# Optimization experiments

Measured on AMD Instinct MI355X. Metric: run time of the kernel, lower is better.

## Reference

```python
import math
import jax, jax.numpy as jnp
from jax import lax

D_MODEL = 2048
BATCH = 2
SEQ = 16384
DEPTH = 4
DEC_BATCH = 8
DEC_SEQ = 4096

GDN_HEADS = 8
GDN_DK = 128
GDN_DV = 128
GDN_CONV = 3
GDN_CHUNK = 64
GDN_WIDTH = GDN_HEADS * GDN_DV
GDN_CONV_CH = 2 * GDN_HEADS * GDN_DK + GDN_HEADS * GDN_DV
SWA_HEADS = 8
SWA_KV_HEADS = 2
SWA_DH = 128
SWA_WINDOW = 128
SWA_BLOCK = 128
SWA_WIDTH = SWA_HEADS * SWA_DH
DIFF_HEADS = 8
DIFF_DH = 64
DIFF_DV = 2 * DIFF_DH
DIFF_WIDTH = DIFF_HEADS * DIFF_DV
DIFF_QBLOCK = 128
N_BRANCH = 3
BRANCH_WIDTH = GDN_WIDTH
NORM_EPS = 1e-6

IN_SIZES = (
    GDN_CONV_CH,
    GDN_WIDTH,
    2 * GDN_HEADS,
    2 * GDN_HEADS,
    SWA_HEADS * SWA_DH,
    2 * SWA_KV_HEADS * SWA_DH,
    SWA_WIDTH,
    2 * DIFF_HEADS * DIFF_DH,
    2 * DIFF_HEADS * DIFF_DH,
    DIFF_WIDTH,
    DIFF_WIDTH,
    N_BRANCH * D_MODEL,
)
IN_WIDTH = sum(IN_SIZES)


def rms_norm(x, gain):
    xf = x.astype(jnp.float32)
    y = xf * lax.rsqrt(jnp.mean(xf * xf, axis=-1, keepdims=True) + NORM_EPS)
    return (y * gain.astype(jnp.float32)).astype(x.dtype)


def l2_normalize(x):
    return x * lax.rsqrt(jnp.sum(x * x, axis=-1, keepdims=True) + NORM_EPS)


def alibi_slopes(n_heads):
    return jnp.asarray([2.0 ** (-8.0 * (h + 1) / n_heads) for h in range(n_heads)], jnp.float32)


def split_columns(a, sizes):
    idx, acc = [], 0
    for s in sizes[:-1]:
        acc += s
        idx.append(acc)
    return jnp.split(a, idx, axis=-1)


def centred_depthwise_conv(x, w):
    k = w.shape[0]
    pad = k // 2
    t = x.shape[1]
    xp = jnp.pad(x, ((0, 0), (pad, pad), (0, 0)))
    return sum(xp[:, j:j + t] * w[j] for j in range(k))


def gated_delta_chunked(q, k, v, g, beta):
    b, t, h, dk = q.shape
    dv = v.shape[-1]
    c = GDN_CHUNK
    n = t // c

    def chunks(a):
        return jnp.moveaxis(a.reshape((b, n, c, h) + a.shape[3:]), 3, 1)

    q, k, v, g, beta = chunks(q), chunks(k), chunks(v), chunks(g), chunks(beta)
    gc = jnp.cumsum(g, axis=-1)
    idx = jnp.arange(c)
    incl = idx[:, None] >= idx[None, :]
    strict = idx[:, None] > idx[None, :]
    decay = jnp.exp(jnp.where(incl, gc[..., :, None] - gc[..., None, :], -jnp.inf))
    kb = k * beta[..., None]
    low = jnp.einsum('bhncd,bhnsd->bhncs', kb, k) * decay * strict
    m = low + jnp.eye(c, dtype=jnp.float32)
    rhs = jnp.concatenate([v * beta[..., None], kb * jnp.exp(gc)[..., None]], axis=-1)
    sol = lax.linalg.triangular_solve(m, rhs, left_side=True, lower=True, unit_diagonal=True)
    u, w = sol[..., :dv], sol[..., dv:]
    qk = jnp.einsum('bhncd,bhnsd->bhncs', q, k) * decay
    q_dec = q * jnp.exp(gc)[..., None]
    g_last = gc[..., -1]
    k_dec = k * jnp.exp(g_last[..., None] - gc)[..., None]

    def step(s, xs):
        q_n, w_n, u_n, qk_n, k_n, gl_n = xs
        v_new = u_n - jnp.einsum('bhcd,bhde->bhce', w_n, s)
        o = jnp.einsum('bhcd,bhde->bhce', q_n, s) + jnp.einsum('bhcs,bhse->bhce', qk_n, v_new)
        s = s * jnp.exp(gl_n)[..., None, None] + jnp.einsum('bhcd,bhce->bhde', k_n, v_new)
        return s, o

    xs = tuple(jnp.moveaxis(a, 2, 0) for a in (q_dec, w, u, qk, k_dec, g_last))
    s0 = jnp.zeros((b, h, dk, dv), jnp.float32)
    _, o = lax.scan(step, s0, xs)
    o = jnp.moveaxis(o, 0, 2)
    return jnp.moveaxis(o, 1, 3).reshape(b, t, h, dv)


def gdn_mixer(qkv, z, beta_raw, a_raw, conv_w, a_log, dt_bias, norm_gain):
    b, t, _ = qkv.shape
    f32 = jnp.float32
    qkv = jax.nn.silu(centred_depthwise_conv(qkv, conv_w)).astype(f32)
    q, k, v = jnp.split(qkv, [GDN_HEADS * GDN_DK, 2 * GDN_HEADS * GDN_DK], axis=-1)
    q = l2_normalize(q.reshape(b, t, GDN_HEADS, GDN_DK)) * (GDN_DK ** -0.5)
    k = l2_normalize(k.reshape(b, t, GDN_HEADS, GDN_DK))
    v = v.reshape(b, t, GDN_HEADS, GDN_DV)
    beta = jax.nn.sigmoid(beta_raw.astype(f32)).reshape(b, t, 2, GDN_HEADS)
    g = -jnp.exp(a_log.astype(f32)) * jax.nn.softplus(a_raw.astype(f32).reshape(b, t, 2, GDN_HEADS) + dt_bias.astype(f32))
    o_fwd = gated_delta_chunked(q, k, v, g[:, :, 0], beta[:, :, 0])
    flip = lambda a: jnp.flip(a, axis=1)
    o_bwd = flip(gated_delta_chunked(flip(q), flip(k), flip(v), flip(g[:, :, 1]), flip(beta[:, :, 1])))
    o = rms_norm(o_fwd + o_bwd, norm_gain).astype(z.dtype)
    return o.reshape(b, t, GDN_WIDTH) * jax.nn.silu(z)


def swa_mixer(q, kv, z, q_gain, k_gain, sink):
    b, t, _ = q.shape
    h, kvh, dh, blk = SWA_HEADS, SWA_KV_HEADS, SWA_DH, SWA_BLOCK
    grp = h // kvh
    nb = t // blk
    q = rms_norm(q.reshape(b, t, h, dh), q_gain)
    k, v = jnp.split(kv, 2, axis=-1)
    k = rms_norm(k.reshape(b, t, kvh, dh), k_gain)
    v = v.reshape(b, t, kvh, dh)

    def neighbourhood(a):
        ap = jnp.pad(a, ((0, 0), (blk, blk), (0, 0), (0, 0)))
        parts = [ap[:, j * blk:j * blk + t].reshape(b, nb, blk, kvh, dh) for j in range(3)]
        return jnp.concatenate(parts, axis=2)

    kb, vb = neighbourhood(k), neighbourhood(v)
    qb = q.reshape(b, nb, blk, kvh, grp, dh)
    s = jnp.einsum('bnqkgd,bnskd->bnkgqs', qb, kb).astype(jnp.float32) * (dh ** -0.5)
    qi = jnp.arange(blk)
    si = jnp.arange(3 * blk)
    rel = si[None, :] - blk - qi[:, None]
    k_pos = jnp.arange(nb)[:, None] * blk - blk + si[None, :]
    valid = (jnp.abs(rel) <= SWA_WINDOW)[None] & ((k_pos >= 0) & (k_pos < t))[:, None, :]
    slopes = alibi_slopes(h).reshape(kvh, grp)
    s = s - slopes[:, :, None, None] * jnp.abs(rel).astype(jnp.float32)
    s = jnp.where(valid[:, None, None], s, -jnp.inf)
    sink_l = sink.astype(jnp.float32).reshape(kvh, grp)[:, :, None, None]
    mx = jnp.maximum(jnp.max(s, axis=-1, keepdims=True), sink_l)
    p = jnp.exp(s - mx)
    p = p / (jnp.sum(p, axis=-1, keepdims=True) + jnp.exp(sink_l - mx))
    o = jnp.einsum('bnkgqs,bnskd->bnqkgd', p.astype(v.dtype), vb)
    return o.reshape(b, t, SWA_WIDTH) * jax.nn.silu(z)


def diff_mixer(q, k, v, z, q_gain, k_gain, lam, norm_gain, lambda_init):
    b, t, _ = q.shape
    h, d, qbk = DIFF_HEADS, DIFF_DH, DIFF_QBLOCK
    nq = t // qbk
    q = rms_norm(q.reshape(b, t, h, 2, d), q_gain)
    k = rms_norm(k.reshape(b, t, h, 2, d), k_gain)
    v = v.reshape(b, t, h, DIFF_DV)
    lf = lam.astype(jnp.float32)
    lmbda = jnp.exp(jnp.sum(lf[0] * lf[1])) - jnp.exp(jnp.sum(lf[2] * lf[3])) + lambda_init
    slopes = alibi_slopes(h)
    k_pos = jnp.arange(t)
    qb = jnp.moveaxis(q.reshape(b, nq, qbk, h, 2, d), 1, 0)

    def block(args):
        q_blk, start = args
        s = jnp.einsum('bqhmd,bshmd->bhmqs', q_blk, k).astype(jnp.float32) * (d ** -0.5)
        q_pos = start + jnp.arange(qbk)
        dist = jnp.abs(q_pos[:, None] - k_pos[None, :]).astype(jnp.float32)
        s = s - slopes[:, None, None, None] * dist
        p = jax.nn.softmax(s, axis=-1)
        a = p[:, :, 0] - lmbda * p[:, :, 1]
        return jnp.einsum('bhqs,bshe->bqhe', a.astype(v.dtype), v)

    o = lax.map(block, (qb, jnp.arange(nq) * qbk))
    o = jnp.moveaxis(o, 0, 1).reshape(b, t, h, DIFF_DV)
    o = rms_norm(o, norm_gain) * (1.0 - lambda_init)
    return o.reshape(b, t, DIFF_WIDTH) * jax.nn.silu(z)


def encoder_layer(x, layer_idx, norm_gain, w_in, conv_w, gdn_a_log, gdn_dt_bias, gdn_norm_gain,
                  swa_q_gain, swa_k_gain, swa_sink, diff_q_gain, diff_k_gain, diff_lambda,
                  diff_norm_gain, w_branch, w_out):
    b, t, _ = x.shape
    hn = rms_norm(x, norm_gain)
    proj = hn @ w_in
    (g_qkv, g_z, g_beta, g_a, s_q, s_kv, s_z, d_q, d_k, d_v, d_z, merge) = split_columns(proj, IN_SIZES)
    y_a = gdn_mixer(g_qkv, g_z, g_beta, g_a, conv_w, gdn_a_log, gdn_dt_bias, gdn_norm_gain)
    y_b = swa_mixer(s_q, s_kv, s_z, swa_q_gain, swa_k_gain, swa_sink)
    lambda_init = 0.8 - 0.6 * math.exp(-0.3 * layer_idx)
    y_c = diff_mixer(d_q, d_k, d_v, d_z, diff_q_gain, diff_k_gain, diff_lambda, diff_norm_gain, lambda_init)
    branches = jnp.stack([y_a, y_b, y_c], axis=2)
    widened = jnp.einsum('btnc,ncd->btnd', branches, w_branch)
    gates = jax.nn.sigmoid(merge.reshape(b, t, N_BRANCH, D_MODEL))
    merged = jnp.sum(gates * widened, axis=2)
    return x + merged @ w_out


def run_trunk(x, norm_gain, w_in, conv_w, gdn_a_log, gdn_dt_bias, gdn_norm_gain, swa_q_gain,
              swa_k_gain, swa_sink, diff_q_gain, diff_k_gain, diff_lambda, diff_norm_gain, w_branch, w_out):
    for l in range(DEPTH):
        x = encoder_layer(x, l, norm_gain[l], w_in[l], conv_w[l], gdn_a_log[l], gdn_dt_bias[l],
                          gdn_norm_gain[l], swa_q_gain[l], swa_k_gain[l], swa_sink[l], diff_q_gain[l],
                          diff_k_gain[l], diff_lambda[l], diff_norm_gain[l], w_branch[l], w_out[l])
    return x


def setup_inputs(seed: int = 0) -> dict:
    key = jax.random.key(seed)
    ks = jax.random.split(key, 20)
    f32 = jnp.float32
    nrm = lambda k, shape: jax.random.normal(k, shape, f32)
    x_prompt = nrm(ks[0], (BATCH, SEQ, D_MODEL))
    x_sample = nrm(ks[1], (DEC_BATCH, DEC_SEQ, D_MODEL))
    norm_gain = 1.0 + 0.02 * nrm(ks[2], (DEPTH, D_MODEL))
    w_in = nrm(ks[3], (DEPTH, D_MODEL, IN_WIDTH)) * (D_MODEL ** -0.5)
    conv_w = nrm(ks[4], (DEPTH, GDN_CONV, GDN_CONV_CH)) * (GDN_CONV ** -0.5)
    gdn_a_log = jnp.log(jax.random.uniform(ks[5], (DEPTH, 2, GDN_HEADS), f32, 1.0, 16.0))
    dt = jnp.exp(jax.random.uniform(ks[6], (DEPTH, 2, GDN_HEADS), f32, math.log(1e-3), math.log(1e-1)))
    gdn_dt_bias = dt + jnp.log(-jnp.expm1(-dt))
    gdn_norm_gain = 1.0 + 0.02 * nrm(ks[7], (DEPTH, GDN_DV))
    swa_q_gain = 1.0 + 0.02 * nrm(ks[8], (DEPTH, SWA_DH))
    swa_k_gain = 1.0 + 0.02 * nrm(ks[9], (DEPTH, SWA_DH))
    swa_sink = 0.5 * nrm(ks[10], (DEPTH, SWA_HEADS))
    diff_q_gain = 1.0 + 0.02 * nrm(ks[11], (DEPTH, DIFF_DH))
    diff_k_gain = 1.0 + 0.02 * nrm(ks[12], (DEPTH, DIFF_DH))
    diff_lambda = 0.1 * nrm(ks[13], (DEPTH, 4, DIFF_DH))
    diff_norm_gain = 1.0 + 0.02 * nrm(ks[14], (DEPTH, DIFF_DV))
    w_branch = nrm(ks[15], (DEPTH, N_BRANCH, BRANCH_WIDTH, D_MODEL)) * (BRANCH_WIDTH ** -0.5)
    w_out = nrm(ks[16], (DEPTH, D_MODEL, D_MODEL)) * ((2.0 * DEPTH * D_MODEL) ** -0.5)
# ... rest of the reference not shown
```

## Files before the change

### kernel.hip

```cpp
#include <hip/hip_runtime.h>
#include <cstdio>
#include <cstdint>
namespace pg8 {
#define PG8_LAS __attribute__((address_space(3)))
typedef unsigned short bf16_t;
typedef short bf16x8 __attribute__((ext_vector_type(8)));
typedef float f32x4 __attribute__((ext_vector_type(4)));
typedef unsigned u32x4 __attribute__((ext_vector_type(4)));
constexpr int BM = 256, BK = 64, HALF = 128, HTB = HALF * BK * 2  , STAGE_BYTES = 8 * HTB, NXCD = 8, WGM = 8;

__host__ __device__ __forceinline__ int lds_byte(int r, int c) { const int st = (r >> 4) * 2 + (c >> 5), rr = r & 15, cc = c & 31, ob = rr * 64 + cc * 2; return st * 1024 + (ob ^ (((ob >> 9) & 1) << 5)); }
__host__ __device__ __forceinline__ void stage_rc(int b, int& R, int& C) { const int st = b / 1024, sb = b % 1024, swz = sb ^ (((sb >> 9) & 1) << 5); R = (st >> 1) * 16 + swz / 64; C = (st & 1) * 32 + (swz % 64) / 2; }
__host__ __device__ __forceinline__ int perm32(int rho) { const int n = rho >> 4, i = rho & 15; return 8 * (i >> 2) + 4 * n + (i & 3); }

struct Unit { int pm, pn; };
struct Gemm { const bf16_t* A; const bf16_t* Bt; int M, N, K; };

struct StaticOrder {
    int nM, nN, nwg, G, c;
    __host__ __device__ void init(int M, int N, int G_, int c_) { nM = M / BM; nN = N / BM; nwg = nM * nN; G = G_; c = c_; }
    __host__ __device__ bool next(int i, Unit& u) const {
        const long L = (long)i * G + c; if (L >= nwg) return false;
        int wgid = (int)L; { const int q = nwg / NXCD, r = nwg % NXCD, xcd = wgid % NXCD, off = wgid / NXCD; wgid = (xcd < r ? xcd * (q + 1) : r * (q + 1) + (xcd - r) * q) + off; }
        const int nig = WGM * nN, gid = wgid / nig, fm = gid * WGM, gsz = (nM - fm) < WGM ? (nM - fm) : WGM;
// ... 11 lines not shown
__device__ __forceinline__ float bflo(unsigned w) { return __uint_as_float(w << 16); }
__device__ __forceinline__ float bfhi(unsigned w) { return __uint_as_float(w & 0xffff0000u); }

struct EpiProj {
    static constexpr bool PERM = true, AFTER_DRAIN = false;
    bf16_t* O; int ldc; int sig_lo, sig_hi; const float* rowss; float inv_d, eps;
    __device__ __forceinline__ void operator()(const f32x4 (&acc)[2][2][4][2], const Unit& u, int wr, int wc, int fr, int fq) const {
        const int row0 = u.pm * BM + wr * 64 + fr, col0 = u.pn * BM + wc * 32 + 8 * fq;
        const bool sig = (u.pn >= sig_lo) && (u.pn < sig_hi);
#pragma unroll
        for (int ai = 0; ai < 2; ++ai)
#pragma unroll
            for (int m = 0; m < 4; ++m) { const int row = row0 + ai * HALF + m * 16; bf16_t* rowp = O + (size_t)row * ldc + col0;
                const float rstd = 1.0f / sqrtf(rowss[row] * inv_d + eps);
#pragma unroll
                for (int bj = 0; bj < 2; ++bj) { f32x4 v0 = acc[ai][bj][m][0] * rstd, v1 = acc[ai][bj][m][1] * rstd;
                    if (sig) {
#pragma unroll
                        for (int j = 0; j < 4; ++j) { v0[j] = sigmoid_f(v0[j]); v1[j] = sigmoid_f(v1[j]); } }
                    u32x4 w; w.x = cvt_pk_bf16(v0[0], v0[1]); w.y = cvt_pk_bf16(v0[2], v0[3]); w.z = cvt_pk_bf16(v1[0], v1[1]); w.w = cvt_pk_bf16(v1[2], v1[3]);
                    *(u32x4*)(rowp + bj * HALF) = w; } }
    }
};
template <int STEP> struct EpiMerge {
    static constexpr bool PERM = true, AFTER_DRAIN = false;
    const bf16_t* G; int ldg; bf16_t* T; int ldt; bf16_t* O; int ldo;
    __device__ __forceinline__ void operator()(const f32x4 (&acc)[2][2][4][2], const Unit& u, int wr, int wc, int fr, int fq) const {
        const int row0 = u.pm * BM + wr * 64 + fr, col0 = u.pn * BM + wc * 32 + 8 * fq;
#pragma unroll
        for (int ai = 0; ai < 2; ++ai)
#pragma unroll
            for (int m = 0; m < 4; ++m) { const size_t row = (size_t)(row0 + ai * HALF + m * 16);
#pragma unroll
                for (int bj = 0; bj < 2; ++bj) { const int col = col0 + bj * HALF;
                    const u32x4 gw = *(const u32x4*)(G + row * ldg + col);
                    f32x4 v0 = acc[ai][bj][m][0], v1 = acc[ai][bj][m][1];
                    v0[0] *= bflo(gw.x); v0[1] *= bfhi(gw.x); v0[2] *= bflo(gw.y); v0[3] *= bfhi(gw.y);
                    v1[0] *= bflo(gw.z); v1[1] *= bfhi(gw.z); v1[2] *= bflo(gw.w); v1[3] *= bfhi(gw.w);
                    if (STEP >= 1) { const u32x4 tw = *(const u32x4*)(T + row * ldt + col);
                        v0[0] += bflo(tw.x); v0[1] += bfhi(tw.x); v0[2] += bflo(tw.y); v0[3] += bfhi(tw.y);
                        v1[0] += bflo(tw.z); v1[1] += bfhi(tw.z); v1[2] += bflo(tw.w); v1[3] += bfhi(tw.w); }
                    u32x4 w; w.x = cvt_pk_bf16(v0[0], v0[1]); w.y = cvt_pk_bf16(v0[2], v0[3]); w.z = cvt_pk_bf16(v1[0], v1[1]); w.w = cvt_pk_bf16(v1[2], v1[3]);
                    if (STEP <= 1) *(u32x4*)(T + row * ldt + col) = w; else *(u32x4*)(O + row * ldo + col) = w;
                    asm volatile("" ::: "memory"); } }
    }
};
struct EpiOut {
    static constexpr bool PERM = false, AFTER_DRAIN = false;
    const float* base; float* out; int ldc; const float* gain_next; bf16_t* hn; float* rowss;
    __device__ __forceinline__ void operator()(const f32x4 (&acc)[2][2][4][2], const Unit& u, int wr, int wc, int fr, int fq) const {
        const int row0 = u.pm * BM + wr * 64 + fr, col0 = u.pn * BM + wc * 32 + 4 * fq;
#pragma unroll
        for (int ai = 0; ai < 2; ++ai)
#pragma unroll
            for (int m = 0; m < 4; ++m) { const int row = row0 + ai * HALF + m * 16; const size_t off = (size_t)row * ldc + col0; float ss = 0.f;
#pragma unroll
                for (int bj = 0; bj < 2; ++bj)
#pragma unroll
                    for (int n = 0; n < 2; ++n) { const f32x4 b = *(const f32x4*)(base + off + bj * HALF + n * 16); const f32x4 x = b + acc[ai][bj][m][n]; *(f32x4*)(out + off + bj * HALF + n * 16) = x;
                        if (gain_next) { const f32x4 g = *(const f32x4*)(gain_next + col0 + bj * HALF + n * 16); ss += (x[0] * x[0] + x[1] * x[1]) + (x[2] * x[2] + x[3] * x[3]);
                            u32x2 w; w.x = cvt_pk_bf16(x[0] * g[0], x[1] * g[1]); w.y = cvt_pk_bf16(x[2] * g[2], x[3] * g[3]); *(u32x2*)(hn + off + bj * HALF + n * 16) = w; } }
                if (gain_next) {
                    ss += __builtin_bit_cast(float, __builtin_amdgcn_ds_swizzle(__builtin_bit_cast(int, ss), 0x1F | (16 << 10)));
                    ss += __shfl_xor(ss, 32);
                    if (fq == 0) __hip_atomic_fetch_add(rowss + row, ss, __ATOMIC_RELAXED, __HIP_MEMORY_SCOPE_AGENT); }
                asm volatile("" ::: "memory"); }
    }
};

template <class Epi, class Sched, bool ALIGN_EPI = false, bool SP2 = false>
__device__ __forceinline__ void gemm_phase(PG8_LAS unsigned char* lds, const Gemm g, const Sched& S, const Epi& E) {
    int tid_ = threadIdx.x; asm volatile("" : "+v"(tid_));
    const int tid = tid_, wid = __builtin_amdgcn_readfirstlane(tid >> 6), lane = tid & 63, wr = wid >> 2, wc = wid & 3, fr = lane & 15, fq = lane >> 4;
    const int K = g.K, nt = K / BK;
    unsigned voffA[2], voffB[2];
#pragma unroll
    for (int i = 0; i < 2; ++i) { int R, C; stage_rc(tid * 16 + i * 8192, R, C); const int Rb = Epi::PERM ? ((R & ~31) + perm32(R & 31)) : R;
        voffA[i] = (unsigned)(R * K + C) * 2u; voffB[i] = (unsigned)(Rb * K + C) * 2u; }
    const size_t kstep = (size_t)(BK * 2);
    const size_t hstep = (size_t)HALF * K * 2;
    const size_t tstep = 2 * hstep;
    const unsigned ldsw = (unsigned)wid * 1024u;
    const int aoff = lds_byte(wr * 64 + fr, fq * 8), boff = lds_byte(wc * 32 + fr, fq * 8);
#define PG8_SA(b, h) (((b) * 2 + (h)) * HTB)
#define PG8_SB(b, h) ((4 + (b) * 2 + (h)) * HTB)
#define PG8_STAGE(bufoff, gbase, voff) do { _Pragma("unroll") for (int _i = 0; _i < 2; ++_i) \
        __builtin_amdgcn_global_load_lds((const unsigned*)((const char*)(gbase) + (voff)[_i]), (PG8_LAS unsigned*)(lds + (bufoff) + ldsw + _i * 8192), 16, 0, 0); } while (0)
#define PG8_LDA(dst, b, h) do { _Pragma("unroll") for (int m = 0; m < 4; ++m) _Pragma("unroll") for (int k = 0; k < 2; ++k) dst[m][k] = *(const PG8_LAS bf16x8*)(lds + PG8_SA(b, h) + aoff + m * 2048 + k * 1024); } while (0)
// ... 327 lines not shown
    for (int e = 0; e < 16; ++e) x[e] = x[e] * rs * g[e] * silu_f(z[e]);
    v4u o0, o1; o0.x = cvtpk(x[0], x[1]); o0.y = cvtpk(x[2], x[3]); o0.z = cvtpk(x[4], x[5]); o0.w = cvtpk(x[6], x[7]);
    o1.x = cvtpk(x[8], x[9]); o1.y = cvtpk(x[10], x[11]); o1.z = cvtpk(x[12], x[13]); o1.w = cvtpk(x[14], x[15]);
    v4u* py = (v4u*)yrow + 2 * lane; py[0] = o0; py[1] = o1;
}
__device__ __forceinline__ void diff_final_row(const unsigned char* ws, int slot0, int np, int rr, float lam, float lambda_init, const bf16* zrow, const float* gain, bf16* yrow, int lane) {
    typedef float f32x2v __attribute__((ext_vector_type(2)));
    const float* PO = (const float*)(ws + WS_PART); const float* PL = (const float*)(ws + WS_PARTL);
    f32x2v o0 = {0.f, 0.f}, o1 = {0.f, 0.f}; float l0 = 0.f, l1 = 0.f;
    for (int p = 0; p < np; ++p) { const int s = slot0 + p;
        o0 += *(const f32x2v*)(PO + ((size_t)(s * 2 + 0) * 256 + rr) * 128 + 2 * lane); o1 += *(const f32x2v*)(PO + ((size_t)(s * 2 + 1) * 256 + rr) * 128 + 2 * lane);
        l0 += PL[(s * 2 + 0) * 256 + rr]; l1 += PL[(s * 2 + 1) * 256 + rr]; }
    const float r0 = 1.0f / l0, r1 = lam / l1;
    const float a = o0.x * r0 - o1.x * r1, b = o0.y * r0 - o1.y * r1;
    const float rs = (1.0f / sqrtf(wave_sum(a * a + b * b) * (1.0f / 128.0f) + NORM_EPS)) * (1.0f - lambda_init);
    const unsigned zw = *(const unsigned*)(zrow + 2 * lane);
    const float ya = a * rs * gain[2 * lane] * silu_f(bflo(zw)), yb = b * rs * gain[2 * lane + 1] * silu_f(bfhi(zw));
    *(unsigned*)(yrow + 2 * lane) = cvtpk(ya, yb);
}
constexpr int D1_QROW = 0, D1_KROW = 17408, D1_KT = 34816, D1_VT = 53248, D1_LM = 71680, D1_TB = 106496, D1_BETA = 143360, D1_GC = 143872, D1_END = 144384;
constexpr int ROWP = 272, TRP = 144, LMP = 272, TBP = 144;
__device__ __forceinline__ unsigned char* gdn_rec(unsigned char* ws, int d, int ci, int h) { return ws + WS_GDN + (((size_t)d * 256 + ci) * 8 + h) * REC_BYTES; }

__device__ __forceinline__ void gdn_prep_unit(LAS unsigned char* lds, unsigned char* ws, const float* conv_w, const float* a_log, const float* dt_bias,
                                              int l, int Tp, int ci, int h, int tid, int wave, int lane) {
    const bf16* PROJ = (const bf16*)(ws + WS_PROJ);
    const int row0 = ci * 64, tin = row0 % Tp; const bool first = (tin == 0), last = (tin + 64 == Tp);
    LAS float* BETA = (LAS float*)(lds + D1_BETA); LAS float* GC = (LAS float*)(lds + D1_GC);
    if (tid < 128) {
        const int d = tid >> 6, r = tid & 63, c = d ? 63 - r : r;
        const bf16* pr = PROJ + (size_t)(row0 + c) * LDP + C_BA;
        const float braw = bf2f(pr[d * 8 + h]), araw = bf2f(pr[16 + d * 8 + h]);
        const float beta = 1.0f / (1.0f + expf(-braw));
        const float x = araw + dt_bias[(l * 2 + d) * 8 + h];
        const float sp = fmaxf(x, 0.f) + log1pf(expf(-fabsf(x)));
        float gcv = -expf(a_log[(l * 2 + d) * 8 + h]) * sp;
#pragma unroll
        for (int off = 1; off < 64; off <<= 1) { const float t = __shfl_up(gcv, off); if (r >= off) gcv += t; }
        BETA[d * 64 + r] = beta; GC[d * 64 + r] = gcv;
        if (r == 63) *(float*)(gdn_rec(ws, d, ci, h) + REC_GAM) = expf(gcv);
    }
    __syncthreads();
    {
        const int sub = tid & 15, ch0 = sub * 8;
#pragma unroll 3
        for (int rnd = 0; rnd < 6; ++rnd) {
            const int it = rnd * 32 + (tid >> 4), mat = it >> 6, c = it & 63;
            const int chan = mat * 1024 + h * 128 + ch0;
            const bf16* px = PROJ + (size_t)(row0 + c) * LDP + C_GQKV + chan;
            const v4u zz = {0u, 0u, 0u, 0u};
            const v4u x1 = *(const v4u*)px;
            const v4u x0 = (c == 0 && first) ? zz : *(const v4u*)(px - LDP);
            const v4u x2 = (c == 63 && last) ? zz : *(const v4u*)(px + LDP);
            const float* cw = conv_w + (size_t)l * 3 * 3072 + chan;
            const f32x4 w0a = *(const f32x4*)cw, w0b = *(const f32x4*)(cw + 4), w1a = *(const f32x4*)(cw + 3072), w1b = *(const f32x4*)(cw + 3072 + 4), w2a = *(const f32x4*)(cw + 6144), w2b = *(const f32x4*)(cw + 6144 + 4);
            const float w0[8] = {w0a.x, w0a.y, w0a.z, w0a.w, w0b.x, w0b.y, w0b.z, w0b.w}, w1[8] = {w1a.x, w1a.y, w1a.z, w1a.w, w1b.x, w1b.y, w1b.z, w1b.w}, w2[8] = {w2a.x, w2a.y, w2a.z, w2a.w, w2b.x, w2b.y, w2b.z, w2b.w};
            const float a0[8] = {bflo(x0.x), bfhi(x0.x), bflo(x0.y), bfhi(x0.y), bflo(x0.z), bfhi(x0.z), bflo(x0.w), bfhi(x0.w)};
            const float a1[8] = {bflo(x1.x), bfhi(x1.x), bflo(x1.y), bfhi(x1.y), bflo(x1.z), bfhi(x1.z), bflo(x1.w), bfhi(x1.w)};
            const float a2[8] = {bflo(x2.x), bfhi(x2.x), bflo(x2.y), bfhi(x2.y), bflo(x2.z), bfhi(x2.z), bflo(x2.w), bfhi(x2.w)};
            float y[8]; float ss = 0.f;
#pragma unroll
            for (int e = 0; e < 8; ++e) { const float a = a0[e] * w0[e] + a1[e] * w1[e] + a2[e] * w2[e]; y[e] = a / (1.0f + expf(-a)); ss += y[e] * y[e]; }
            if (mat < 2) {
                ss += xshfl<1>(ss); ss += xshfl<2>(ss); ss += xshfl<4>(ss); ss += xshfl<8>(ss);
                float rs = 1.0f / sqrtf(ss + NORM_EPS); if (mat == 0) rs *= 0.08838834764831845f;
#pragma unroll
                for (int e = 0; e < 8; ++e) y[e] *= rs;
            }
            if (mat == 0) {
                v4u o; o.x = cvtpk(y[0], y[1]); o.y = cvtpk(y[2], y[3]); o.z = cvtpk(y[4], y[5]); o.w = cvtpk(y[6], y[7]);
                *(LAS v4u*)(lds + D1_QROW + c * ROWP + ch0 * 2) = o;
                const int t = ch0 >> 5, kk = ch0 & 31, s = kk >> 4, b = (kk >> 3) & 1;
#pragma unroll
                for (int d = 0; d < 2; ++d) { const int r = d ? 63 - c : c; const float e = expf(GC[d * 64 + r]); const int i = r >> 5, rr = r & 31;
                    unsigned char* fb = gdn_rec(ws, d, ci, h) + REC_FQ + (((i * 4 + t) * 2 + s) * 64) * 16 + b * 8;
                    v2u lo, hi2; lo.x = cvtpk(y[0] * e, y[1] * e); lo.y = cvtpk(y[2] * e, y[3] * e); hi2.x = cvtpk(y[4] * e, y[5] * e); hi2.y = cvtpk(y[6] * e, y[7] * e);
                    *(v2u*)(fb + rr * 16) = lo; *(v2u*)(fb + (rr + 32) * 16) = hi2; }
            } else if (mat == 1) {
                v4u o; o.x = cvtpk(y[0], y[1]); o.y = cvtpk(y[2], y[3]); o.z = cvtpk(y[4], y[5]); o.w = cvtpk(y[6], y[7]);
                *(LAS v4u*)(lds + D1_KROW + c * ROWP + ch0 * 2) = o;
#pragma unroll
                for (int e = 0; e < 8; ++e) *(LAS bf16*)(lds + D1_KT + (ch0 + e) * TRP + c * 2) = f2bf1(y[e]);
            } else {
#pragma unroll
                for (int e = 0; e < 8; ++e) *(LAS bf16*)(lds + D1_VT + (ch0 + e) * TRP + c * 2) = f2bf1(y[e]);
            }
        }
    }
    __syncthreads();
    {
        const int r32 = lane & 31, hi = lane >> 5;
#pragma unroll 1
        for (int k = wave; k < 12; k += 8) {
            const int d = k / 6, sel = k % 6;
            int ta, tb; int boff;
            if (sel < 3) { ta = (sel >= 1); tb = (sel == 2); boff = D1_KROW; }
            else { ta = (sel == 5); tb = (sel >= 4); boff = D1_QROW; }
            const int ra = 32 * ta + r32, rb = 32 * tb + r32;
            const int rowa = d ? 63 - ra : ra, rowb = d ? 63 - rb : rb;
            const LAS unsigned char* pa = lds + D1_KROW + rowa * ROWP + hi * 16; const LAS unsigned char* pb = lds + boff + rowb * ROWP + hi * 16;
            f32x16 acc = {0.f, 0.f, 0.f, 0.f, 0.f, 0.f, 0.f, 0.f, 0.f, 0.f, 0.f, 0.f, 0.f, 0.f, 0.f, 0.f};
#pragma unroll
            for (int s = 0; s < 8; ++s) acc = MFMA32(*(const LAS bf16x8*)(pa + s * 32), *(const LAS bf16x8*)(pb + s * 32), acc);
            const int colp = 32 * tb + r32;
            const float gcc = GC[d * 64 + colp];
            if (sel < 3) {
                LAS float* Lm = (LAS float*)(lds + D1_LM + d * 17408);
#pragma unroll
                for (int r = 0; r < 16; ++r) { const int rp = 32 * ta + crow(r, hi);
                    const float v = (rp > colp) ? BETA[d * 64 + rp] * acc[r] * expf(GC[d * 64 + rp] - gcc) : 0.f;
                    Lm[rp * (LMP / 4) + colp] = v; }
            } else {
                float v[16];
#pragma unroll
                for (int r = 0; r < 16; ++r) { const int cp = 32 * ta + crow(r, hi);
                    v[r] = (colp >= cp) ? acc[r] * expf(gcc - GC[d * 64 + cp]) : 0.f; }
                unsigned char* fb = gdn_rec(ws, d, ci, h) + REC_FQK + (((tb * 2 + ta) * 2) * 64 + lane) * 16;
                v4u o0, o1; o0.x = cvtpk(v[0], v[1]); o0.y = cvtpk(v[2], v[3]); o0.z = cvtpk(v[4], v[5]); o0.w = cvtpk(v[6], v[7]);
                o1.x = cvtpk(v[8], v[9]); o1.y = cvtpk(v[10], v[11]); o1.z = cvtpk(v[12], v[13]); o1.w = cvtpk(v[14], v[15]);
                *(v4u*)fb = o0; *(v4u*)(fb + 1024) = o1;
            }
        }
    }
    __syncthreads();
    if (wave < 2) {
        const int d = wave, j = lane;
        const LAS float* Lm = (const LAS float*)(lds + D1_LM + d * 17408);
        const float bj = BETA[d * 64 + j], bgj = bj * expf(GC[d * 64 + j]);
        const int col = d ? 63 - j : j;
        LAS unsigned char* tb = lds + D1_TB + d * 18432 + col * 2;
        float t[64];
#pragma unroll
        for (int r = 0; r < 64; ++r) {
            float a4[4] = {(r == j) ? 1.f : 0.f, 0.f, 0.f, 0.f};
#pragma unroll
            for (int m4 = 0; m4 < (r + 3) / 4; ++m4) { const f32x4 lv = *(const LAS f32x4*)(Lm + r * (LMP / 4) + m4 * 4);
#pragma unroll
                for (int e = 0; e < 4; ++e) if (m4 * 4 + e < r) a4[e] -= lv[e] * t[m4 * 4 + e]; }
            const float a = (a4[0] + a4[1]) + (a4[2] + a4[3]);
            t[r] = a;
            *(LAS bf16*)(tb + r * TBP) = f2bf1(a * bj); *(LAS bf16*)(tb + 9216 + r * TBP) = f2bf1(a * bgj);
        }
    } else {
        const int rr = lane & 31, hh = lane >> 5;
#pragma unroll 1
        for (int f = wave - 2; f < 32; f += 6) {
            const int d = f >> 4, t = (f >> 2) & 3, ip = (f >> 1) & 1, s = f & 1;
            const int c0 = 32 * ip + 16 * s + 4 * hh;
            const float gl = GC[d * 64 + 63];
            const LAS unsigned char* kt = lds + D1_KT + (32 * t + rr) * TRP;
            float ea[4], eb[4];
#pragma unroll
            for (int x = 0; x < 4; ++x) { ea[x] = expf(gl - GC[d * 64 + c0 + x]); eb[x] = expf(gl - GC[d * 64 + c0 + 8 + x]); }
            float ka[4], kb[4];
            if (d == 0) { const v2u wa = *(const LAS v2u*)(kt + c0 * 2), wb = *(const LAS v2u*)(kt + (c0 + 8) * 2);
                ka[0] = bflo(wa.x); ka[1] = bfhi(wa.x); ka[2] = bflo(wa.y); ka[3] = bfhi(wa.y); kb[0] = bflo(wb.x); kb[1] = bfhi(wb.x); kb[2] = bflo(wb.y); kb[3] = bfhi(wb.y); }
            else { const v2u wa = *(const LAS v2u*)(kt + (60 - c0) * 2), wb = *(const LAS v2u*)(kt + (52 - c0) * 2);
                ka[3] = bflo(wa.x); ka[2] = bfhi(wa.x); ka[1] = bflo(wa.y); ka[0] = bfhi(wa.y); kb[3] = bflo(wb.x); kb[2] = bfhi(wb.x); kb[1] = bflo(wb.y); kb[0] = bfhi(wb.y); }
            v4u o; o.x = cvtpk(ka[0] * ea[0], ka[1] * ea[1]); o.y = cvtpk(ka[2] * ea[2], ka[3] * ea[3]); o.z = cvtpk(kb[0] * eb[0], kb[1] * eb[1]); o.w = cvtpk(kb[2] * eb[2], kb[3] * eb[3]);
            *(v4u*)(gdn_rec(ws, d, ci, h) + REC_FK + (((t * 2 + ip) * 2 + s) * 64 + lane) * 16) = o;
        }
    }
    __syncthreads();
    {
        const int r32 = lane & 31, hi = lane >> 5;
#pragma unroll 1
        for (int f = wave; f < 32; f += 8) {
            const int d = f >> 4, kind = (f >> 3) & 1, idx = f & 7;
            const LAS unsigned char* pa; const LAS unsigned char* pb;
            if (kind == 0) { const int i = idx >> 2, w = idx & 3;
                pa = lds + D1_TB + d * 18432 + (32 * i + r32) * TBP + hi * 16; pb = lds + D1_VT + (32 * w + r32) * TRP + hi * 16; }
            else { const int t = idx >> 1, i = idx & 1;
                pa = lds + D1_KT + (32 * t + r32) * TRP + hi * 16; pb = lds + D1_TB + d * 18432 + 9216 + (32 * i + r32) * TBP + hi * 16; }
            f32x16 acc = {0.f, 0.f, 0.f, 0.f, 0.f, 0.f, 0.f, 0.f, 0.f, 0.f, 0.f, 0.f, 0.f, 0.f, 0.f, 0.f};
#pragma unroll
            for (int s = 0; s < 4; ++s) acc = MFMA32(*(const LAS bf16x8*)(pa + s * 32), *(const LAS bf16x8*)(pb + s * 32), acc);
            const float sg = kind ? -1.f : 1.f;
            v4u o0, o1; o0.x = cvtpk(sg * acc[0], sg * acc[1]); o0.y = cvtpk(sg * acc[2], sg * acc[3]); o0.z = cvtpk(sg * acc[4], sg * acc[5]); o0.w = cvtpk(sg * acc[6], sg * acc[7]);
            o1.x = cvtpk(sg * acc[8], sg * acc[9]); o1.y = cvtpk(sg * acc[10], sg * acc[11]); o1.z = cvtpk(sg * acc[12], sg * acc[13]); o1.w = cvtpk(sg * acc[14], sg * acc[15]);
            if (kind == 0) { const int i = idx >> 2, w = idx & 3; unsigned char* fb = gdn_rec(ws, d, ci, h) + REC_FU + ((w * 2 + i) * 64 + lane) * 32; *(v4u*)fb = o0; *(v4u*)(fb + 16) = o1; }
            else { const int t = idx >> 1, i = idx & 1; unsigned char* fb = gdn_rec(ws, d, ci, h) + REC_FW + (((i * 4 + t) * 2) * 64 + lane) * 16; *(v4u*)fb = o0; *(v4u*)(fb + 1024) = o1; }
        }
    }
    __syncthreads();
}
__device__ __forceinline__ bf16x8 pack8(const f32x16& v, int s) {
    v4u w; w.x = cvtpk(v[8 * s + 0], v[8 * s + 1]); w.y = cvtpk(v[8 * s + 2], v[8 * s + 3]); w.z = cvtpk(v[8 * s + 4], v[8 * s + 5]); w.w = cvtpk(v[8 * s + 6], v[8 * s + 7]);
// ... 488 lines not shown
                __syncthreads();
            }
        }
        SEAM(pb + 3);
        if (PH_ON(5) && IN(pb + 4)) {
            LAUNDER_TID();
            const bf16* OD = (const bf16*)(ws + WS_ODIR);
            const float* gng = gdn_norm_gain + l * 128;
            for (int m = gw; m < PASS_ROWS; m += ngw)
                gdn_final_row(OD + (size_t)m * 1024, OD + (size_t)(PASS_ROWS + m) * 1024, PROJ + (size_t)m * LDP + C_GZ, gng, (bf16*)(ws + WS_Y) + (size_t)m * 1024, lane);
            { DIFF_BOUND(bdf); const bool fixf = (bdf * LOG2E < 60.f) && (bdf == bdf);
              DIFF_TABLE(bdf, fixf);
              const float* dl = diff_lambda + l * 256; const float* dng = diff_norm_gain + l * 128;
              const float lin = 0.8f - 0.6f * expf(-0.3f * (float)l);
              const float lam = expf(wave_sum(dl[lane] * dl[64 + lane])) - expf(wave_sum(dl[128 + lane] * dl[192 + lane])) + lin;
              const int nqb = Tp / 256;
              for (int hh = 7; hh >= 0; --hh) { const int np = TBR(T_NPH + hh); if (np <= 1) continue; const int pb0 = TBR(T_PB + hh);
                  for (int m = gw; m < PASS_ROWS; m += ngw) { const int sq = m / Tp, t = m - sq * Tp, qb = t >> 8, rr = t & 255;
                      diff_final_row(ws, pb0 + (sq * nqb + qb) * np, np, rr, lam, lin, PROJ + (size_t)m * LDP + C_DZ + hh * 128, dng, (bf16*)(ws + WS_Y + 2 * SZ_Y1) + (size_t)m * 1024 + hh * 128, lane); } } }
        }
        SEAM(pb + 4);
        if (PH_ON(6) && IN(pb + 5)) for (int rep = 0; rep < NREP(6); ++rep) {
            if (rep) xcd_barrier(bar);
            pg8::StaticOrder S; S.init(PASS_ROWS, DM, G, bx);
            unsigned char* wsp = ws;
            if (PH4_ON(0)) { pg8::Gemm g{(const bf16*)(wsp + WS_Y), (const bf16*)(wsp + WS_WBR + (size_t)(l * 3 + 0) * SZ_WBR_1), PASS_ROWS, DM, 1024};
              pg8::EpiMerge<0> E{(const bf16*)(wsp + WS_PROJ) + C_GATE, LDP, (bf16*)(wsp + WS_MTMP), DM, (bf16*)(wsp + WS_MRG), DM}; pg8::gemm_phase<pg8::EpiMerge<0>, pg8::StaticOrder, true, true>(lds, g, S, E); }
            asm volatile("" : "+s"(wsp) :: "memory");
            if (PH4_ON(1)) { pg8::Gemm g{(const bf16*)(wsp + WS_Y + SZ_Y1), (const bf16*)(wsp + WS_WBR + (size_t)(l * 3 + 1) * SZ_WBR_1), PASS_ROWS, DM, 1024};
              pg8::EpiMerge<1> E{(const bf16*)(wsp + WS_PROJ) + C_GATE + DM, LDP, (bf16*)(wsp + WS_MTMP), DM, (bf16*)(wsp + WS_MRG), DM}; pg8::gemm_phase<pg8::EpiMerge<1>, pg8::StaticOrder, true, true>(lds, g, S, E); }
            asm volatile("" : "+s"(wsp) :: "memory");
            if (PH4_ON(2)) { pg8::Gemm g{(const bf16*)(wsp + WS_Y + 2 * SZ_Y1), (const bf16*)(wsp + WS_WBR + (size_t)(l * 3 + 2) * SZ_WBR_1), PASS_ROWS, DM, 1024};
              pg8::EpiMerge<2> E{(const bf16*)(wsp + WS_PROJ) + C_GATE + 2 * DM, LDP, (bf16*)(wsp + WS_MTMP), DM, (bf16*)(wsp + WS_MRG), DM}; pg8::gemm_phase<pg8::EpiMerge<2>, pg8::StaticOrder, true, true>(lds, g, S, E); }
        }
        SEAM(pb + 5);
        if (PH_ON(7) && IN(pb + 6)) for (int rep = 0; rep < ((l == 0) ? NREP(7) : 1); ++rep) {
            if (rep) xcd_barrier(bar);
            pg8::Gemm g{MRG, (const bf16*)(ws + WS_WOUT + (size_t)l * SZ_WOUT_L), PASS_ROWS, DM, DM}; pg8::StaticOrder S; S.init(PASS_ROWS, DM, G, bx);
            pg8::EpiOut E{XIN(), args.out + (size_t)p * PASS_ROWS * DM, DM, (l + 1 < DEPTH) ? norm_gain + (l + 1) * DM : (const float*)nullptr, HNp, (float*)(ws + WS_ROWSS) + (size_t)(l + 1 < DEPTH ? l + 1 : l) * NTOK + (size_t)p * PASS_ROWS};
            pg8::gemm_phase<pg8::EpiOut, pg8::StaticOrder, true, true>(lds, g, S, E);
        }
    }
#undef IN
#undef SEAM
#undef TBR
#undef T_GT
#undef T_PB
#undef T_NPH
#undef T_NDF
#undef DIFF_TABLE
#undef DIFF_BOUND
#undef XIN
#undef x_prompt
#undef x_sample
#undef norm_gain
#undef w_in
// ... 45 lines not shown
```

Before: 36.88 ms.

## Fuse three branch merge GEMMs into one phase, split GDN triangular solve, batch epilogue loads

The three per-branch merge GEMMs become a single GEMM phase whose scheduler interleaves the three branches per output tile, so each tile's branches run back to back. The gate and partial-sum loads in the merge and output epilogues are grouped in pairs of rows to overlap memory latency. In GDN prep, the 64x64 triangular inverse is split into two 32x32 diagonal solves on four waves plus an MFMA-based off-diagonal block, and expf is replaced by __expf. Risks: the merge ordering relies on the T buffer being written by branch 0 before branches 1 and 2 read it, and __expf lowers precision.

```diff
diff --git a/kernel.hip b/kernel.hip
--- a/kernel.hip
+++ b/kernel.hip
@@ -57,48 +57,76 @@
                     *(u32x4*)(rowp + bj * HALF) = w; } }
     }
 };
-template <int STEP> struct EpiMerge {
+struct EpiMerge {
     static constexpr bool PERM = true, AFTER_DRAIN = false;
     const bf16_t* G; int ldg; bf16_t* T; int ldt; bf16_t* O; int ldo;
     __device__ __forceinline__ void operator()(const f32x4 (&acc)[2][2][4][2], const Unit& u, int wr, int wc, int fr, int fq) const {
-        const int row0 = u.pm * BM + wr * 64 + fr, col0 = u.pn * BM + wc * 32 + 8 * fq;
+        const int n = u.pm >> 6, pm = u.pm & 63, pn = u.pn & 7;
+        const int row0 = pm * BM + wr * 64 + fr, col0 = pn * BM + wc * 32 + 8 * fq;
+        const bf16_t* Gn = G + n * 2048;
 #pragma unroll
         for (int ai = 0; ai < 2; ++ai)
 #pragma unroll
-            for (int m = 0; m < 4; ++m) { const size_t row = (size_t)(row0 + ai * HALF + m * 16);
-#pragma unroll
-                for (int bj = 0; bj < 2; ++bj) { const int col = col0 + bj * HALF;
-                    const u32x4 gw = *(const u32x4*)(G + row * ldg + col);
-                    f32x4 v0 = acc[ai][bj][m][0], v1 = acc[ai][bj][m][1];
-                    v0[0] *= bflo(gw.x); v0[1] *= bfhi(gw.x); v0[2] *= bflo(gw.y); v0[3] *= bfhi(gw.y);
-                    v1[0] *= bflo(gw.z); v1[1] *= bfhi(gw.z); v1[2] *= bflo(gw.w); v1[3] *= bfhi(gw.w);
-                    if (STEP >= 1) { const u32x4 tw = *(const u32x4*)(T + row * ldt + col);
-                        v0[0] += bflo(tw.x); v0[1] += bfhi(tw.x); v0[2] += bflo(tw.y); v0[3] += bfhi(tw.y);
-                        v1[0] += bflo(tw.z); v1[1] += bfhi(tw.z); v1[2] += bflo(tw.w); v1[3] += bfhi(tw.w); }
-                    u32x4 w; w.x = cvt_pk_bf16(v0[0], v0[1]); w.y = cvt_pk_bf16(v0[2], v0[3]); w.z = cvt_pk_bf16(v1[0], v1[1]); w.w = cvt_pk_bf16(v1[2], v1[3]);
-                    if (STEP <= 1) *(u32x4*)(T + row * ldt + col) = w; else *(u32x4*)(O + row * ldo + col) = w;
-                    asm volatile("" ::: "memory"); } }
-    }
+            for (int m2 = 0; m2 < 4; m2 += 2) {
+                u32x4 gw[2][2], tw[2][2];
+#pragma unroll
+                for (int mm = 0; mm < 2; ++mm)
+#pragma unroll
+                    for (int bj = 0; bj < 2; ++bj) { const size_t row = (size_t)(row0 + ai * HALF + (m2 + mm) * 16); const int col = col0 + bj * HALF;
+                        gw[mm][bj] = *(const u32x4*)(Gn + row * ldg + col); if (n >= 1) tw[mm][bj] = *(const u32x4*)(T + row * ldt + col); else tw[mm][bj] = (u32x4){0u, 0u, 0u, 0u}; }
+#pragma unroll
+                for (int mm = 0; mm < 2; ++mm)
+#pragma unroll
+                    for (int bj = 0; bj < 2; ++bj) { const int m = m2 + mm; const size_t row = (size_t)(row0 + ai * HALF + m * 16); const int col = col0 + bj * HALF;
+                        const u32x4 g = gw[mm][bj], t = tw[mm][bj];
+                        f32x4 v0 = acc[ai][bj][m][0], v1 = acc[ai][bj][m][1];
+                        v0[0] = v0[0] * bflo(g.x) + bflo(t.x); v0[1] = v0[1] * bfhi(g.x) + bfhi(t.x); v0[2] = v0[2] * bflo(g.y) + bflo(t.y); v0[3] = v0[3] * bfhi(g.y) + bfhi(t.y);
+                        v1[0] = v1[0] * bflo(g.z) + bflo(t.z); v1[1] = v1[1] * bfhi(g.z) + bfhi(t.z); v1[2] = v1[2] * bflo(g.w) + bflo(t.w); v1[3] = v1[3] * bfhi(g.w) + bfhi(t.w);
+                        u32x4 w; w.x = cvt_pk_bf16(v0[0], v0[1]); w.y = cvt_pk_bf16(v0[2], v0[3]); w.z = cvt_pk_bf16(v1[0], v1[1]); w.w = cvt_pk_bf16(v1[2], v1[3]);
+                        if (n <= 1) *(u32x4*)(T + row * ldt + col) = w; else *(u32x4*)(O + row * ldo + col) = w; }
+                asm volatile("" ::: "memory"); }
+    }
+};
+struct MergeOrder {
+    StaticOrder S;
+    __device__ __forceinline__ bool next(int i, Unit& u) const { const int ou = i / 3, n = i - ou * 3; Unit v; if (!S.next(ou, v)) return false; u.pm = n * 64 + v.pm; u.pn = n * 8 + v.pn; return true; }
+    __device__ __forceinline__ void a_ready(const Unit&) const {}
+    __device__ __forceinline__ void done(const Unit&) const {}
 };
 struct EpiOut {
     static constexpr bool PERM = false, AFTER_DRAIN = false;
     const float* base; float* out; int ldc; const float* gain_next; bf16_t* hn; float* rowss;
     __device__ __forceinline__ void operator()(const f32x4 (&acc)[2][2][4][2], const Unit& u, int wr, int wc, int fr, int fq) const {
         const int row0 = u.pm * BM + wr * 64 + fr, col0 = u.pn * BM + wc * 32 + 4 * fq;
+        f32x4 gn[2][2];
+        if (gain_next) {
+#pragma unroll
+            for (int bj = 0; bj < 2; ++bj)
+#pragma unroll
+                for (int n = 0; n < 2; ++n) gn[bj][n] = *(const f32x4*)(gain_next + col0 + bj * HALF + n * 16); }
 #pragma unroll
         for (int ai = 0; ai < 2; ++ai)
 #pragma unroll
-            for (int m = 0; m < 4; ++m) { const int row = row0 + ai * HALF + m * 16; const size_t off = (size_t)row * ldc + col0; float ss = 0.f;
-#pragma unroll
-                for (int bj = 0; bj < 2; ++bj)
-#pragma unroll
-                    for (int n = 0; n < 2; ++n) { const f32x4 b = *(const f32x4*)(base + off + bj * HALF + n * 16); const f32x4 x = b + acc[ai][bj][m][n]; *(f32x4*)(out + off + bj * HALF + n * 16) = x;
-                        if (gain_next) { const f32x4 g = *(const f32x4*)(gain_next + col0 + bj * HALF + n * 16); ss += (x[0] * x[0] + x[1] * x[1]) + (x[2] * x[2] + x[3] * x[3]);
-                            u32x2 w; w.x = cvt_pk_bf16(x[0] * g[0], x[1] * g[1]); w.y = cvt_pk_bf16(x[2] * g[2], x[3] * g[3]); *(u32x2*)(hn + off + bj * HALF + n * 16) = w; } }
-                if (gain_next) {
-                    ss += __builtin_bit_cast(float, __builtin_amdgcn_ds_swizzle(__builtin_bit_cast(int, ss), 0x1F | (16 << 10)));
-                    ss += __shfl_xor(ss, 32);
-                    if (fq == 0) __hip_atomic_fetch_add(rowss + row, ss, __ATOMIC_RELAXED, __HIP_MEMORY_SCOPE_AGENT); }
+            for (int m2 = 0; m2 < 4; m2 += 2) {
+                f32x4 bb[2][2][2];
+#pragma unroll
+                for (int mm = 0; mm < 2; ++mm)
+#pragma unroll
+                    for (int bj = 0; bj < 2; ++bj)
+#pragma unroll
+                        for (int n = 0; n < 2; ++n) bb[mm][bj][n] = *(const f32x4*)(base + (size_t)(row0 + ai * HALF + (m2 + mm) * 16) * ldc + col0 + bj * HALF + n * 16);
+#pragma unroll
+                for (int mm = 0; mm < 2; ++mm) { const int m = m2 + mm; const int row = row0 + ai * HALF + m * 16; const size_t off = (size_t)row * ldc + col0; float ss = 0.f;
+#pragma unroll
+                    for (int bj = 0; bj < 2; ++bj)
+#pragma unroll
+                        for (int n = 0; n < 2; ++n) { const f32x4 x = bb[mm][bj][n] + acc[ai][bj][m][n]; *(f32x4*)(out + off + bj * HALF + n * 16) = x;
+                            if (gain_next) { const f32x4 g = gn[bj][n]; ss += (x[0] * x[0] + x[1] * x[1]) + (x[2] * x[2] + x[3] * x[3]);
+                                u32x2 w; w.x = cvt_pk_bf16(x[0] * g[0], x[1] * g[1]); w.y = cvt_pk_bf16(x[2] * g[2], x[3] * g[3]); *(u32x2*)(hn + off + bj * HALF + n * 16) = w; } }
+                    if (gain_next) {
+                        ss += __builtin_bit_cast(float, __builtin_amdgcn_ds_swizzle(__builtin_bit_cast(int, ss), 0x1F | (16 << 10)));
+                        ss += __shfl_xor(ss, 32);
+                        if (fq == 0) __hip_atomic_fetch_add(rowss + row, ss, __ATOMIC_RELAXED, __HIP_MEMORY_SCOPE_AGENT); } }
                 asm volatile("" ::: "memory"); }
     }
 };
@@ -472,6 +500,9 @@
 constexpr int ROWP = 272, TRP = 144, LMP = 272, TBP = 144;
 __device__ __forceinline__ unsigned char* gdn_rec(unsigned char* ws, int d, int ci, int h) { return ws + WS_GDN + (((size_t)d * 256 + ci) * 8 + h) * REC_BYTES; }
 
+#ifndef DUP_D1
+#define DUP_D1 0
+#endif
 __device__ __forceinline__ void gdn_prep_unit(LAS unsigned char* lds, unsigned char* ws, const float* conv_w, const float* a_log, const float* dt_bias,
                                               int l, int Tp, int ci, int h, int tid, int wave, int lane) {
     const bf16* PROJ = (const bf16*)(ws + WS_PROJ);
@@ -481,17 +512,17 @@
         const int d = tid >> 6, r = tid & 63, c = d ? 63 - r : r;
         const bf16* pr = PROJ + (size_t)(row0 + c) * LDP + C_BA;
         const float braw = bf2f(pr[d * 8 + h]), araw = bf2f(pr[16 + d * 8 + h]);
-        const float beta = 1.0f / (1.0f + expf(-braw));
+        const float beta = 1.0f / (1.0f + __expf(-braw));
         const float x = araw + dt_bias[(l * 2 + d) * 8 + h];
-        const float sp = fmaxf(x, 0.f) + log1pf(expf(-fabsf(x)));
-        float gcv = -expf(a_log[(l * 2 + d) * 8 + h]) * sp;
+        const float sp = fmaxf(x, 0.f) + log1pf(__expf(-fabsf(x)));
+        float gcv = -__expf(a_log[(l * 2 + d) * 8 + h]) * sp;
 #pragma unroll
         for (int off = 1; off < 64; off <<= 1) { const float t = __shfl_up(gcv, off); if (r >= off) gcv += t; }
         BETA[d * 64 + r] = beta; GC[d * 64 + r] = gcv;
-        if (r == 63) *(float*)(gdn_rec(ws, d, ci, h) + REC_GAM) = expf(gcv);
+        if (r == 63) *(float*)(gdn_rec(ws, d, ci, h) + REC_GAM) = __expf(gcv);
     }
     __syncthreads();
-    {
+    for (int rep1 = 0; rep1 < (DUP_D1 == 1 ? 2 : 1); ++rep1) {
         const int sub = tid & 15, ch0 = sub * 8;
 #pragma unroll 3
         for (int rnd = 0; rnd < 6; ++rnd) {
@@ -510,7 +541,7 @@
             const float a2[8] = {bflo(x2.x), bfhi(x2.x), bflo(x2.y), bfhi(x2.y), bflo(x2.z), bfhi(x2.z), bflo(x2.w), bfhi(x2.w)};
             float y[8]; float ss = 0.f;
 #pragma unroll
-            for (int e = 0; e < 8; ++e) { const float a = a0[e] * w0[e] + a1[e] * w1[e] + a2[e] * w2[e]; y[e] = a / (1.0f + expf(-a)); ss += y[e] * y[e]; }
+            for (int e = 0; e < 8; ++e) { const float a = a0[e] * w0[e] + a1[e] * w1[e] + a2[e] * w2[e]; y[e] = a / (1.0f + __expf(-a)); ss += y[e] * y[e]; }
             if (mat < 2) {
                 ss += xshfl<1>(ss); ss += xshfl<2>(ss); ss += xshfl<4>(ss); ss += xshfl<8>(ss);
                 float rs = 1.0f / sqrtf(ss + NORM_EPS); if (mat == 0) rs *= 0.08838834764831845f;
@@ -522,7 +553,7 @@
                 *(LAS v4u*)(lds + D1_QROW + c * ROWP + ch0 * 2) = o;
                 const int t = ch0 >> 5, kk = ch0 & 31, s = kk >> 4, b = (kk >> 3) & 1;
 #pragma unroll
-                for (int d = 0; d < 2; ++d) { const int r = d ? 63 - c : c; const float e = expf(GC[d * 64 + r]); const int i = r >> 5, rr = r & 31;
+                for (int d = 0; d < 2; ++d) { const int r = d ? 63 - c : c; const float e = __expf(GC[d * 64 + r]); const int i = r >> 5, rr = r & 31;
                     unsigned char* fb = gdn_rec(ws, d, ci, h) + REC_FQ + (((i * 4 + t) * 2 + s) * 64) * 16 + b * 8;
                     v2u lo, hi2; lo.x = cvtpk(y[0] * e, y[1] * e); lo.y = cvtpk(y[2] * e, y[3] * e); hi2.x = cvtpk(y[4] * e, y[5] * e); hi2.y = cvtpk(y[6] * e, y[7] * e);
                     *(v2u*)(fb + rr * 16) = lo; *(v2u*)(fb + (rr + 32) * 16) = hi2; }
@@ -538,7 +569,7 @@
         }
     }
     __syncthreads();
-    {
+    for (int rep2 = 0; rep2 < (DUP_D1 == 2 ? 2 : 1); ++rep2) {
         const int r32 = lane & 31, hi = lane >> 5;
 #pragma unroll 1
         for (int k = wave; k < 12; k += 8) {
@@ -558,13 +589,13 @@
                 LAS float* Lm = (LAS float*)(lds + D1_LM + d * 17408);
 #pragma unroll
                 for (int r = 0; r < 16; ++r) { const int rp = 32 * ta + crow(r, hi);
-                    const float v = (rp > colp) ? BETA[d * 64 + rp] * acc[r] * expf(GC[d * 64 + rp] - gcc) : 0.f;
+                    const float v = (rp > colp) ? BETA[d * 64 + rp] * acc[r] * __expf(GC[d * 64 + rp] - gcc) : 0.f;
                     Lm[rp * (LMP / 4) + colp] = v; }
             } else {
                 float v[16];
 #pragma unroll
                 for (int r = 0; r < 16; ++r) { const int cp = 32 * ta + crow(r, hi);
-                    v[r] = (colp >= cp) ? acc[r] * expf(gcc - GC[d * 64 + cp]) : 0.f; }
+                    v[r] = (colp >= cp) ? acc[r] * __expf(gcc - GC[d * 64 + cp]) : 0.f; }
                 unsigned char* fb = gdn_rec(ws, d, ci, h) + REC_FQK + (((tb * 2 + ta) * 2) * 64 + lane) * 16;
                 v4u o0, o1; o0.x = cvtpk(v[0], v[1]); o0.y = cvtpk(v[2], v[3]); o0.z = cvtpk(v[4], v[5]); o0.w = cvtpk(v[6], v[7]);
                 o1.x = cvtpk(v[8], v[9]); o1.y = cvtpk(v[10], v[11]); o1.z = cvtpk(v[12], v[13]); o1.w = cvtpk(v[14], v[15]);
@@ -573,35 +604,44 @@
         }
     }
     __syncthreads();
-    if (wave < 2) {
-        const int d = wave, j = lane;
-        const LAS float* Lm = (const LAS float*)(lds + D1_LM + d * 17408);
-        const float bj = BETA[d * 64 + j], bgj = bj * expf(GC[d * 64 + j]);
-        const int col = d ? 63 - j : j;
-        LAS unsigned char* tb = lds + D1_TB + d * 18432 + col * 2;
-        float t[64];
-#pragma unroll
-        for (int r = 0; r < 64; ++r) {
-            float a4[4] = {(r == j) ? 1.f : 0.f, 0.f, 0.f, 0.f};
-#pragma unroll
-            for (int m4 = 0; m4 < (r + 3) / 4; ++m4) { const f32x4 lv = *(const LAS f32x4*)(Lm + r * (LMP / 4) + m4 * 4);
-#pragma unroll
-                for (int e = 0; e < 4; ++e) if (m4 * 4 + e < r) a4[e] -= lv[e] * t[m4 * 4 + e]; }
-            const float a = (a4[0] + a4[1]) + (a4[2] + a4[3]);
-            t[r] = a;
-            *(LAS bf16*)(tb + r * TBP) = f2bf1(a * bj); *(LAS bf16*)(tb + 9216 + r * TBP) = f2bf1(a * bgj);
+    constexpr int D1_TS = D1_QROW;
+    for (int rep3 = 0; rep3 < (DUP_D1 == 3 ? 2 : 1); ++rep3)
+    if (wave < 4) {
+        const int d = wave >> 1, blk = wave & 1, j = lane & 31, jp = 32 * blk + j;
+        const LAS float* Lm = (const LAS float*)(lds + D1_LM + d * 17408) + (32 * blk) * (LMP / 4) + 32 * blk;
+        const float bj = BETA[d * 64 + jp], bgj = bj * __expf(GC[d * 64 + jp]);
+        const int col = d ? 63 - jp : jp;
+        LAS unsigned char* tb = lds + D1_TB + d * 18432 + (32 * blk) * TBP + col * 2;
+        LAS float* ts = (LAS float*)(lds + D1_TS + (d * 2 + blk) * 4352) + j;
+        if (lane < 32) {
+            float t[32];
+#pragma unroll
+            for (int r = 0; r < 32; ++r) {
+                float a4[4] = {(r == j) ? 1.f : 0.f, 0.f, 0.f, 0.f};
+#pragma unroll
+                for (int m4 = 0; m4 < (r + 3) / 4; ++m4) { const f32x4 lv = *(const LAS f32x4*)(Lm + r * (LMP / 4) + m4 * 4);
+#pragma unroll
+                    for (int e = 0; e < 4; ++e) if (m4 * 4 + e < r) a4[e] -= lv[e] * t[m4 * 4 + e]; }
+                const float a = (a4[0] + a4[1]) + (a4[2] + a4[3]);
+                t[r] = a; ts[r * 33] = a;
+                *(LAS bf16*)(tb + r * TBP) = f2bf1(a * bj); *(LAS bf16*)(tb + 9216 + r * TBP) = f2bf1(a * bgj);
+            }
+        } else if (blk == 0) {
+            const int colz = d ? 63 - (32 + j) : 32 + j; LAS unsigned char* tz = lds + D1_TB + d * 18432 + colz * 2;
+#pragma unroll
+            for (int r = 0; r < 32; ++r) { *(LAS bf16*)(tz + r * TBP) = (bf16)0; *(LAS bf16*)(tz + 9216 + r * TBP) = (bf16)0; }
         }
     } else {
         const int rr = lane & 31, hh = lane >> 5;
 #pragma unroll 1
-        for (int f = wave - 2; f < 32; f += 6) {
+        for (int f = wave - 4; f < 32; f += 4) {
             const int d = f >> 4, t = (f >> 2) & 3, ip = (f >> 1) & 1, s = f & 1;
             const int c0 = 32 * ip + 16 * s + 4 * hh;
             const float gl = GC[d * 64 + 63];
             const LAS unsigned char* kt = lds + D1_KT + (32 * t + rr) * TRP;
             float ea[4], eb[4];
 #pragma unroll
-            for (int x = 0; x < 4; ++x) { ea[x] = expf(gl - GC[d * 64 + c0 + x]); eb[x] = expf(gl - GC[d * 64 + c0 + 8 + x]); }
+            for (int x = 0; x < 4; ++x) { ea[x] = __expf(gl - GC[d * 64 + c0 + x]); eb[x] = __expf(gl - GC[d * 64 + c0 + 8 + x]); }
             float ka[4], kb[4];
             if (d == 0) { const v2u wa = *(const LAS v2u*)(kt + c0 * 2), wb = *(const LAS v2u*)(kt + (c0 + 8) * 2);
                 ka[0] = bflo(wa.x); ka[1] = bfhi(wa.x); ka[2] = bflo(wa.y); ka[3] = bfhi(wa.y); kb[0] = bflo(wb.x); kb[1] = bfhi(wb.x); kb[2] = bflo(wb.y); kb[3] = bfhi(wb.y); }
@@ -612,7 +652,26 @@
         }
     }
     __syncthreads();
-    {
+    if (wave < 2) {
+        const int d = wave, i = lane & 31, hh = lane >> 5;
+        const LAS float* L21 = (const LAS float*)(lds + D1_LM + d * 17408) + (32 + i) * (LMP / 4);
+        const LAS float* T11 = (const LAS float*)(lds + D1_TS + (d * 2 + 0) * 4352);
+        const LAS float* T22 = (const LAS float*)(lds + D1_TS + (d * 2 + 1) * 4352);
+        f32x16 P = {0.f, 0.f, 0.f, 0.f, 0.f, 0.f, 0.f, 0.f, 0.f, 0.f, 0.f, 0.f, 0.f, 0.f, 0.f, 0.f};
+#pragma unroll
+        for (int s = 0; s < 16; ++s) P = __builtin_amdgcn_mfma_f32_32x32x2f32(L21[2 * s + hh], T11[(2 * s + hh) * 33 + i], P, 0, 0, 0);
+        f32x16 R = {0.f, 0.f, 0.f, 0.f, 0.f, 0.f, 0.f, 0.f, 0.f, 0.f, 0.f, 0.f, 0.f, 0.f, 0.f, 0.f};
+#pragma unroll
+        for (int s = 0; s < 16; ++s) R = __builtin_amdgcn_mfma_f32_32x32x2f32(T22[i * 33 + crow(s, hh)], P[s], R, 0, 0, 0);
+        const float bj = BETA[d * 64 + i], bgj = bj * __expf(GC[d * 64 + i]);
+        const int col = d ? 63 - i : i;
+        LAS unsigned char* tb = lds + D1_TB + d * 18432 + 32 * TBP + col * 2;
+#pragma unroll
+        for (int r = 0; r < 16; ++r) { const float a = -R[r]; const int row = crow(r, hh);
+            *(LAS bf16*)(tb + row * TBP) = f2bf1(a * bj); *(LAS bf16*)(tb + 9216 + row * TBP) = f2bf1(a * bgj); }
+    }
+    __syncthreads();
+    for (int rep4 = 0; rep4 < (DUP_D1 == 4 ? 2 : 1); ++rep4) {
         const int r32 = lane & 31, hi = lane >> 5;
 #pragma unroll 1
         for (int f = wave; f < 32; f += 8) {
@@ -1147,16 +1206,10 @@
         SEAM(pb + 4);
         if (PH_ON(6) && IN(pb + 5)) for (int rep = 0; rep < NREP(6); ++rep) {
             if (rep) xcd_barrier(bar);
-            pg8::StaticOrder S; S.init(PASS_ROWS, DM, G, bx);
-            unsigned char* wsp = ws;
-            if (PH4_ON(0)) { pg8::Gemm g{(const bf16*)(wsp + WS_Y), (const bf16*)(wsp + WS_WBR + (size_t)(l * 3 + 0) * SZ_WBR_1), PASS_ROWS, DM, 1024};
-              pg8::EpiMerge<0> E{(const bf16*)(wsp + WS_PROJ) + C_GATE, LDP, (bf16*)(wsp + WS_MTMP), DM, (bf16*)(wsp + WS_MRG), DM}; pg8::gemm_phase<pg8::EpiMerge<0>, pg8::StaticOrder, true, true>(lds, g, S, E); }
-            asm volatile("" : "+s"(wsp) :: "memory");
-            if (PH4_ON(1)) { pg8::Gemm g{(const bf16*)(wsp + WS_Y + SZ_Y1), (const bf16*)(wsp + WS_WBR + (size_t)(l * 3 + 1) * SZ_WBR_1), PASS_ROWS, DM, 1024};
-              pg8::EpiMerge<1> E{(const bf16*)(wsp + WS_PROJ) + C_GATE + DM, LDP, (bf16*)(wsp + WS_MTMP), DM, (bf16*)(wsp + WS_MRG), DM}; pg8::gemm_phase<pg8::EpiMerge<1>, pg8::StaticOrder, true, true>(lds, g, S, E); }
-            asm volatile("" : "+s"(wsp) :: "memory");
-            if (PH4_ON(2)) { pg8::Gemm g{(const bf16*)(wsp + WS_Y + 2 * SZ_Y1), (const bf16*)(wsp + WS_WBR + (size_t)(l * 3 + 2) * SZ_WBR_1), PASS_ROWS, DM, 1024};
-              pg8::EpiMerge<2> E{(const bf16*)(wsp + WS_PROJ) + C_GATE + 2 * DM, LDP, (bf16*)(wsp + WS_MTMP), DM, (bf16*)(wsp + WS_MRG), DM}; pg8::gemm_phase<pg8::EpiMerge<2>, pg8::StaticOrder, true, true>(lds, g, S, E); }
+            pg8::MergeOrder S; S.S.init(PASS_ROWS, DM, G, bx);
+            pg8::Gemm g{(const bf16*)(ws + WS_Y), (const bf16*)(ws + WS_WBR + (size_t)(l * 3) * SZ_WBR_1), 3 * PASS_ROWS, 3 * DM, 1024};
+            pg8::EpiMerge E{PROJ + C_GATE, LDP, (bf16*)(ws + WS_MTMP), DM, MRG, DM};
+            pg8::gemm_phase<pg8::EpiMerge, pg8::MergeOrder, true, true>(lds, g, S, E);
         }
         SEAM(pb + 5);
         if (PH_ON(7) && IN(pb + 6)) for (int rep = 0; rep < ((l == 0) ? NREP(7) : 1); ++rep) {
```

Result: faster. 35.73 ms (-3.1%).
